# Kernel optimization log

Hardware: AMD Instinct MI355X
Metric: run time of the kernel (lower is better)

Reference implementation:

```python
"""Hybrid decoder trunk (YOCO-style dual path).

Layers 0..N_A-1: short gated convolution mixer + squared-ReLU MLP + per-layer embedding.
The residual stream after layer N_A-1 produces ONE shared K/V. Layers N_A..DEPTH-1:
differential attention (own queries, shared K/V, shared T5 relative bias) + squared-ReLU MLP
+ per-layer embedding. Final RMSNorm.

Inputs:  x (BATCH, SEQ, D_MODEL), p (DEPTH, BATCH, SEQ, PLE_DIM), parameters.
Output:  (BATCH, SEQ, D_MODEL).
"""
import math
import jax, jax.numpy as jnp
from jax import lax


D_MODEL = 1024
BATCH = 2
SEQ = 8192
DEPTH = 4

N_A = DEPTH // 2
N_B = DEPTH - N_A
N_HEADS = 8
HEAD_DIM = D_MODEL // N_HEADS // 2
V_HEAD_DIM = 2 * HEAD_DIM
QK_WIDTH = N_HEADS * 2 * HEAD_DIM
V_WIDTH = N_HEADS * V_HEAD_DIM
D_FF = 4 * D_MODEL
PLE_DIM = 256
CONV_WIDTH = 3
NUM_BUCKETS = 32
MAX_DISTANCE = 128
Q_BLOCK = 128
EPS = 1e-6


def rmsnorm(x, g):
    xf = x.astype(jnp.float32)
    y = xf * lax.rsqrt(jnp.mean(xf * xf, axis=-1, keepdims=True) + EPS)
    return (y * g.astype(jnp.float32)).astype(x.dtype)


def t5_causal_bucket(rel):
    n = jnp.maximum(-rel, 0)
    max_exact = NUM_BUCKETS // 2
    nf = jnp.maximum(n, 1).astype(jnp.float32)
    large = max_exact + (jnp.log(nf / max_exact) / math.log(MAX_DISTANCE / max_exact)
                         * (NUM_BUCKETS - max_exact)).astype(jnp.int32)
    large = jnp.minimum(large, NUM_BUCKETS - 1)
    return jnp.where(n < max_exact, n, large)


def short_conv_mixer(h, w_in, w_conv, w_out):
    bcz = h @ w_in
    b, c, z = jnp.split(bcz, 3, axis=-1)
    u = lax.conv_general_dilated(
        c * z, w_conv[:, None, :], window_strides=(1,),
        padding=[(CONV_WIDTH - 1, 0)],
        dimension_numbers=('NWC', 'WIO', 'NWC'),
        feature_group_count=D_MODEL)
    return (b * u) @ w_out


def squared_relu_mlp(h, w1, w2):
    return jnp.square(jax.nn.relu(h @ w1)) @ w2


def shared_kv(x, g_kv, w_k, w_v):
    bsz, seq, _ = x.shape
    h = rmsnorm(x, g_kv)
    k = (h @ w_k).reshape(bsz, seq, N_HEADS, 2, HEAD_DIM).transpose(0, 2, 3, 1, 4)
    v = (h @ w_v).reshape(bsz, seq, N_HEADS, V_HEAD_DIM).transpose(0, 2, 1, 3)
    return k, v


def diff_attention(h, k, v, w_q, lq1, lk1, lq2, lk2, g_subln, w_o, rel_bias, lambda_init):
    bsz, seq, _ = h.shape
    nb = seq // Q_BLOCK
    q = (h @ w_q).reshape(bsz, nb, Q_BLOCK, N_HEADS, 2, HEAD_DIM).transpose(1, 0, 3, 4, 2, 5)
    f32 = jnp.float32
    lam = (jnp.exp(jnp.sum(lq1.astype(f32) * lk1.astype(f32)))
           - jnp.exp(jnp.sum(lq2.astype(f32) * lk2.astype(f32))) + lambda_init)
    kpos = jnp.arange(seq, dtype=jnp.int32)
    scale = HEAD_DIM ** -0.5

    def block(args):
        q_blk, blk = args
        qpos = blk * Q_BLOCK + jnp.arange(Q_BLOCK, dtype=jnp.int32)
        rel = kpos[None, :] - qpos[:, None]
        bias = rel_bias[t5_causal_bucket(rel)].astype(f32).transpose(2, 0, 1)
        logits = jnp.einsum('bhmqd,bhmkd->bhmqk', q_blk, k).astype(f32) * scale + bias[None, :, None]
        logits = jnp.where(rel <= 0, logits, -jnp.inf)
        probs = jax.nn.softmax(logits, axis=-1)
        attn = probs[:, :, 0] - lam * probs[:, :, 1]
        return jnp.einsum('bhqk,bhkd->bhqd', attn.astype(v.dtype), v)

    o = lax.map(block, (q, jnp.arange(nb, dtype=jnp.int32)))
    o = o.transpose(1, 0, 3, 2, 4).reshape(bsz, seq, N_HEADS, V_HEAD_DIM)
    o = rmsnorm(o, g_subln) * (1.0 - lambda_init)
    return o.reshape(bsz, seq, V_WIDTH) @ w_o


def setup_inputs(seed: int = 0) -> dict:
    key = jax.random.key(seed)
    ks = jax.random.split(key, 24)

    def nrm(k, shape, scale):
        return jax.random.normal(k, shape, jnp.float32) * scale

    def gain(k, shape):
        return 1.0 + 0.02 * jax.random.normal(k, shape, jnp.float32)

    return {
        'x': nrm(ks[0], (BATCH, SEQ, D_MODEL), 1.0),
        'p': nrm(ks[1], (DEPTH, BATCH, SEQ, PLE_DIM), 1.0),
        'g_mix': gain(ks[2], (DEPTH, D_MODEL)),
        'w_conv_in': nrm(ks[3], (N_A, D_MODEL, 3 * D_MODEL), D_MODEL ** -0.5),
        'w_conv': nrm(ks[4], (N_A, CONV_WIDTH, D_MODEL), CONV_WIDTH ** -0.5),
        'w_conv_out': nrm(ks[5], (N_A, D_MODEL, D_MODEL), D_MODEL ** -0.5),
        'g_kv': gain(ks[6], (D_MODEL,)),
        'w_k': nrm(ks[7], (D_MODEL, QK_WIDTH), D_MODEL ** -0.5),
        'w_v': nrm(ks[8], (D_MODEL, V_WIDTH), D_MODEL ** -0.5),
        'w_q': nrm(ks[9], (N_B, D_MODEL, QK_WIDTH), D_MODEL ** -0.5),
        'lam_q1': nrm(ks[10], (N_B, HEAD_DIM), 0.1),
        'lam_k1': nrm(ks[11], (N_B, HEAD_DIM), 0.1),
        'lam_q2': nrm(ks[12], (N_B, HEAD_DIM), 0.1),
        'lam_k2': nrm(ks[13], (N_B, HEAD_DIM), 0.1),
        'g_subln': gain(ks[14], (N_B, V_HEAD_DIM)),
        'w_o': nrm(ks[15], (N_B, V_WIDTH, D_MODEL), V_WIDTH ** -0.5),
        'rel_bias': nrm(ks[16], (NUM_BUCKETS, N_HEADS), 0.1),
        'g_ffn': gain(ks[17], (DEPTH, D_MODEL)),
        'w_mlp_in': nrm(ks[18], (DEPTH, D_MODEL, D_FF), D_MODEL ** -0.5),
        'w_mlp_out': nrm(ks[19], (DEPTH, D_FF, D_MODEL), D_FF ** -0.5),
        'g_ple': gain(ks[20], (DEPTH, D_MODEL)),
        'w_ple_gate': nrm(ks[21], (DEPTH, D_MODEL, D_MODEL), D_MODEL ** -0.5),
        'w_ple_proj': nrm(ks[22], (DEPTH, PLE_DIM, D_MODEL), PLE_DIM ** -0.5),
        'g_final': gain(ks[23], (D_MODEL,)),
    }


def reference(x, p, g_mix, w_conv_in, w_conv, w_conv_out, g_kv, w_k, w_v, w_q,
              lam_q1, lam_k1, lam_q2, lam_k2, g_subln, w_o, rel_bias,
              g_ffn, w_mlp_in, w_mlp_out, g_ple, w_ple_gate, w_ple_proj, g_final):
    k = None
    v = None
    for layer in range(DEPTH):
        if layer < N_A:
            h = rmsnorm(x, g_mix[layer])
            x = x + short_conv_mixer(h, w_conv_in[layer], w_conv[layer], w_conv_out[layer])
        else:
            if layer == N_A:
                k, v = shared_kv(x, g_kv, w_k, w_v)
            j = layer - N_A
            lambda_init = 0.8 - 0.6 * math.exp(-0.3 * layer)
            h = rmsnorm(x, g_mix[layer])
            x = x + diff_attention(h, k, v, w_q[j], lam_q1[j], lam_k1[j], lam_q2[j], lam_k2[j],
                                   g_subln[j], w_o[j], rel_bias, lambda_init)
        x = x + squared_relu_mlp(rmsnorm(x, g_ffn[layer]), w_mlp_in[layer], w_mlp_out[layer])
        gate = jax.nn.sigmoid(rmsnorm(x, g_ple[layer]) @ w_ple_gate[layer])
        x = x + gate * (p[layer] @ w_ple_proj[layer])
    return rmsnorm(x, g_final)
```

## Files before the change

### kernel.hip

```cpp
#include <hip/hip_runtime.h>
#include <hip/hip_cooperative_groups.h>
#include <cstdio>
#include <cstdint>
namespace cg = cooperative_groups;
#include <hip/hip_bf16.h>
#include <cmath>
namespace pg8 {
#define PG8_LAS __attribute__((address_space(3)))
typedef unsigned short bf16_t;
typedef short bf16x8 __attribute__((ext_vector_type(8)));
typedef float f32x4 __attribute__((ext_vector_type(4)));
typedef unsigned u32x4 __attribute__((ext_vector_type(4)));
constexpr int BM = 256, BK = 64, HALF = 128, HTB = HALF * BK * 2  , STAGE_BYTES = 8 * HTB, NXCD = 8, WGM = 8;

__host__ __device__ __forceinline__ int lds_byte(int r, int c) { const int st = (r >> 4) * 2 + (c >> 5), rr = r & 15, cc = c & 31, ob = rr * 64 + cc * 2; return st * 1024 + (ob ^ (((ob >> 9) & 1) << 5)); }
__host__ __device__ __forceinline__ void stage_rc(int b, int& R, int& C) { const int st = b / 1024, sb = b % 1024, swz = sb ^ (((sb >> 9) & 1) << 5); R = (st >> 1) * 16 + swz / 64; C = (st & 1) * 32 + (swz % 64) / 2; }
__host__ __device__ __forceinline__ int perm32(int rho) { const int n = rho >> 4, i = rho & 15; return 8 * (i >> 2) + 4 * n + (i & 3); }

struct Unit { int pm, pn; };
struct Gemm { const bf16_t* A; const bf16_t* Bt; int M, N, K; };

struct StaticOrder {
    int nM, nN, nwg, G, c;
    __host__ __device__ void init(int M, int N, int G_, int c_) { nM = M / BM; nN = N / BM; nwg = nM * nN; G = G_; c = c_; }
// ... 310 lines not shown
  const bf16*Kh=K+rowbase*DM+qkcol,*Vh=V+rowbase*DM+vcol;
  const unsigned lds0=(unsigned)(uintptr_t)shm;
  float*wsf=(float*)(shm+LDS_WS)+wid*64;
  const bf16*ksrc=Kh+(long)lane*DM+wid*8;
  const bf16*vsrc=Vh+(long)(16*(wid&3)+(lane>>2))*DM+(wid>>2)*32+(lane&3)*8;
  const unsigned kdst=lds0+LDS_K+wid*1024, vdst=lds0+LDS_V+wid*1024;
  #define DMA_K(t,slot) glds16(ksrc+(long)(t)*KVBLK*DM,(unsigned)__builtin_amdgcn_readfirstlane(kdst+(slot)))
  #define DMA_V(t,slot) glds16(vsrc+(long)(t)*KVBLK*DM,(unsigned)__builtin_amdgcn_readfirstlane(vdst+(slot)))
  const int vb0=(int)(lds0+LDS_V)+((lane>>4)&1)*32+(lane&3)*8+(4*hi+((lane&15)>>2))*64;
  const char*Kbase=shm+LDS_K; bf16x8 kf[8];
  const lds_cptr shm3=(lds_cptr)shm; const lds_cptr kp0=shm3+LDS_K+hi*1024+r32*16; const lds_cptr vp0=shm3+LDS_V+((lane>>4)&1)*32+(lane&3)*8+(4*hi+((lane&15)>>2))*64;
  const int NT=(q0+QB)/KVBLK;
  DMA_K(0,0);DMA_V(0,0);DMA_K(1,SLOTB);
  bf16x8 qr[4];
  #pragma unroll
  for(int d0=0;d0<4;++d0)qr[d0]=*reinterpret_cast<const bf16x8*>(&Qw[(long)r32*DM+d0*16+hi*8]);
  float mhat=0.f,l_reg=0.f;f32x16 o[2];o[0]=f32x16{};o[1]=f32x16{};
  const int qrel=wid*QBLK+r32;
  #define CMASK(P0,P1,t) do{int jb_=(t)-(NT-4); if(jb_>=-2)cmask(P0,P1,jb_,qrel,hi,dtab);}while(0)
  bool resc=false;
  #define START(P0,P1) do{ const float rm=rowmax(P0,P1); resc=false; \
    { const float dl=rm; mhat=fadd_s(mhat,dl); \
      _Pragma("unroll") for(int r=0;r<16;++r){P0[r]=fsub_s(P0[r],dl);P1[r]=fsub_s(P1[r],dl);} } \
    _Pragma("unroll") for(int r=0;r<16;++r)P0[r]=__builtin_amdgcn_exp2f(P0[r]); }while(0)
  #define RESC() do{ if(resc){ asm volatile("s_waitcnt lgkmcnt(0)":::"memory"); \
      _Pragma("unroll") for(int d_=0;d_<2;++d_) _Pragma("unroll") for(int r=0;r<16;++r)o[d_][r]*=wsf[crow(r,hi)]; } }while(0)
  f32x16 pA0,pA1,pB0,pB1;
  int sl_prev=0,sl_cur=0,sl_next=SLOTB;
  #define ROT() do{sl_prev=sl_cur;sl_cur=sl_next;sl_next=(sl_next==(NSLOT-1)*SLOTB)?0:sl_next+SLOTB;}while(0)
  DMA_K(2,2*SLOTB);
  WAIT_BAR(3);
  qkt(pA0,pA1,Kbase,qr,r32,hi);asm volatile("s_nop 15\n\ts_nop 7":"+v"(pA0),"+v"(pA1));CMASK(pA0,pA1,0);
  START(pA0,pA1);
  _Pragma("unroll") for(int r=0;r<16;++r)pA1[r]=__builtin_amdgcn_exp2f(pA1[r]);
  WAIT_BAR(0);
  DMA_K(3,0);DMA_V(1,SLOTB);
  ROT();
  kload8(kf,kp0+sl_cur);
  WAIT_BAR(2);
  s16x4 vlo[8],vhi[8]; u32x4 pw0,pw1,pw2,pw3; const f32x16 Z16=f32x16{};
  #define PKW(P,B) cvtpk_s(P[B],P[B+1])
  #define PAF(k) __builtin_bit_cast(bf16x8,pw##k)
  #define VFR(i) (bf16x8){vlo[i][0],vlo[i][1],vlo[i][2],vlo[i][3],vhi[i][0],vhi[i][1],vhi[i][2],vhi[i][3]}
  #define PIN(x) asm volatile("":"+v"(x))
  #define MX3(a,b,c) __builtin_fmaxf(__builtin_fmaxf((a),(b)),(c))
  #define GAPA(MF,A0,A1,A2,A3,W0,W1,PW) do{ MF; sacc+=A0; sacc+=A1; sacc+=A2; sacc+=A3; PIN(sacc); W0; W1; PIN(PW); SBAR(); }while(0)
  #define EX(v) __builtin_amdgcn_exp2f(v)
  #define GAPB(MF,X,B) do{ MF; X[B]=EX(X[B]-mhat); X[B+1]=EX(X[B+1]-mhat); X[B+2]=EX(X[B+2]-mhat); X[B+3]=EX(X[B+3]-mhat); PIN(X); SBAR(); }while(0)
  #define VRD(i) do{ vlo[i]=vtr(vp_+(((i)>>2)*4096+((i)&3)*1024)); vhi[i]=vtr(vp_+(((i)>>2)*4096+((i)&3)*1024+512)); }while(0)
  #define KRD(G,j) do{ if(G){ kload2(kf,kp0+sl_next,j); SBAR(); } }while(0)
  #define STEP(C0,C1,P0,P1,t,GK,GV,GL) do{ SBAR(); \
    const lds_cptr vp_=vp0+sl_prev; \
    VRD(0); SBAR(); float sacc=(P0[0]+P0[1]); \
    GAPA(C0=__builtin_amdgcn_mfma_f32_32x32x16_bf16(kf[0],qr[0],Z16,0,0,0), P0[2],P0[3],P0[4],P0[5],     pw0[0]=PKW(P0,0), pw0[1]=PKW(P0,2), pw0); \
    VRD(4); SBAR(); GAPA(C1=__builtin_amdgcn_mfma_f32_32x32x16_bf16(kf[1],qr[0],Z16,0,0,0), P0[6],P0[7],P0[8],P0[9],     pw0[2]=PKW(P0,4), pw0[3]=PKW(P0,6), pw0); \
    VRD(1); SBAR(); GAPA(C0=__builtin_amdgcn_mfma_f32_32x32x16_bf16(kf[2],qr[1],C0,0,0,0),   P0[10],P0[11],P0[12],P0[13], pw1[0]=PKW(P0,8), pw1[1]=PKW(P0,10), pw1); \
    VRD(5); SBAR(); GAPA(C1=__builtin_amdgcn_mfma_f32_32x32x16_bf16(kf[3],qr[1],C1,0,0,0),   P0[14],P0[15],P1[0],P1[1],   pw1[2]=PKW(P0,12),pw1[3]=PKW(P0,14), pw1); \
    VRD(2); SBAR(); GAPA(C0=__builtin_amdgcn_mfma_f32_32x32x16_bf16(kf[4],qr[2],C0,0,0,0),   P1[2],P1[3],P1[4],P1[5],     pw2[0]=PKW(P1,0), pw2[1]=PKW(P1,2), pw2); \
    VRD(6); SBAR(); GAPA(C1=__builtin_amdgcn_mfma_f32_32x32x16_bf16(kf[5],qr[2],C1,0,0,0),   P1[6],P1[7],P1[8],P1[9],     pw2[2]=PKW(P1,4), pw2[3]=PKW(P1,6), pw2); \
    VRD(3); SBAR(); GAPA(C0=__builtin_amdgcn_mfma_f32_32x32x16_bf16(kf[6],qr[3],C0,0,0,0),   P1[10],P1[11],P1[12],P1[13], pw3[0]=PKW(P1,8), pw3[1]=PKW(P1,10), pw3); \
    VRD(7); SBAR(); GAPA(C1=__builtin_amdgcn_mfma_f32_32x32x16_bf16(kf[7],qr[3],C1,0,0,0),   P1[14],P1[15],0.f,0.f,       pw3[2]=PKW(P1,12),pw3[3]=PKW(P1,14), pw3); \
    l_reg+=sacc; \
    if(GK){DMA_K((t)+3,sl_cur);} if(GV){DMA_V((t)+1,sl_next);} \
    CMASK(C0,C1,t); \
    { float a=MX3(C0[0],C0[1],C1[0]),b=MX3(C0[2],C0[3],C1[1]); a=MX3(a,C1[2],C1[3]); \
      _Pragma("unroll") for(int r=4;r<16;r+=4){a=MX3(a,C0[r],C0[r+1]);b=MX3(b,C0[r+2],C0[r+3]);a=MX3(a,C1[r],C1[r+1]);b=MX3(b,C1[r+2],C1[r+3]);} \
      float rm=__builtin_fmaxf(a,b); { auto rr=__builtin_amdgcn_permlane32_swap(__float_as_uint(rm),__float_as_uint(rm),false,false); rm=__builtin_fmaxf(__uint_as_float(rr[0]),__uint_as_float(rr[1])); } \
      rm-=mhat; resc=false; \
      if(__builtin_expect(__any(rm>(float)THRL),0)){ const float dl=__builtin_fmaxf(rm,0.f); mhat+=dl; \
        const float f=__builtin_amdgcn_exp2f(-dl); l_reg*=f; if(hi==0)wsf[r32]=f; resc=true; } } \
    SBAR(); \
    GAPB(o[0]=__builtin_amdgcn_mfma_f32_32x32x16_bf16(PAF(0),VFR(0),o[0],0,0,0), C0,0); \
    GAPB(o[1]=__builtin_amdgcn_mfma_f32_32x32x16_bf16(PAF(0),VFR(4),o[1],0,0,0), C0,4); \
    KRD(GL,0); GAPB(o[0]=__builtin_amdgcn_mfma_f32_32x32x16_bf16(PAF(1),VFR(1),o[0],0,0,0), C0,8); \
    KRD(GL,1); GAPB(o[1]=__builtin_amdgcn_mfma_f32_32x32x16_bf16(PAF(1),VFR(5),o[1],0,0,0), C0,12); \
    KRD(GL,2); GAPB(o[0]=__builtin_amdgcn_mfma_f32_32x32x16_bf16(PAF(2),VFR(2),o[0],0,0,0), C1,0); \
    KRD(GL,3); GAPB(o[1]=__builtin_amdgcn_mfma_f32_32x32x16_bf16(PAF(2),VFR(6),o[1],0,0,0), C1,4); \
    GAPB(o[0]=__builtin_amdgcn_mfma_f32_32x32x16_bf16(PAF(3),VFR(3),o[0],0,0,0), C1,8); \
    GAPB(o[1]=__builtin_amdgcn_mfma_f32_32x32x16_bf16(PAF(3),VFR(7),o[1],0,0,0), C1,12); \
    }while(0)
  int t=1;
  #undef CMASK
  #define CMASK(P0,P1,t) do{}while(0)
  for(;t+7<NT;t+=2){
    STEP(pB0,pB1,pA0,pA1,t,true,true,true);     WAIT_BAR(2); RESC(); ROT();
    STEP(pA0,pA1,pB0,pB1,t+1,true,true,true);   WAIT_BAR(2); RESC(); ROT();
  }
  #undef CMASK
  #define CMASK(P0,P1,t) do{int jb_=(t)-(NT-4); if(jb_>=-2)cmask(P0,P1,jb_,qrel,hi,dtab);}while(0)
  #define ENDW(tt) do{ if((tt)+3<NT){WAIT_BAR(2);} else if((tt)+2<NT){WAIT_BAR(1);} else {WAIT_BAR(0);} }while(0)
  for(;t+1<NT;t+=2){
    STEP(pB0,pB1,pA0,pA1,t,(t+3<NT),(t+1<NT),(t+1<NT));       ENDW(t);   RESC(); ROT();
    STEP(pA0,pA1,pB0,pB1,t+1,(t+4<NT),(t+2<NT),(t+2<NT));     ENDW(t+1); RESC(); ROT();
  }
  STEP(pB0,pB1,pA0,pA1,NT-1,false,false,false); RESC();
  { float sacc=pB0[0]+pB0[1]; _Pragma("unroll") for(int r=2;r<16;++r)sacc+=pB0[r]; _Pragma("unroll") for(int r=0;r<16;++r)sacc+=pB1[r]; l_reg+=sacc;
    pw0=(u32x4){PKW(pB0,0),PKW(pB0,2),PKW(pB0,4),PKW(pB0,6)};pw1=(u32x4){PKW(pB0,8),PKW(pB0,10),PKW(pB0,12),PKW(pB0,14)};pw2=(u32x4){PKW(pB1,0),PKW(pB1,2),PKW(pB1,4),PKW(pB1,6)};pw3=(u32x4){PKW(pB1,8),PKW(pB1,10),PKW(pB1,12),PKW(pB1,14)};
    SBAR(); pv(o,vb0+sl_cur,PAF(0),PAF(1),PAF(2),PAF(3)); }
  #undef PKW
  #undef PAF
  #undef VFR
  #undef PIN
  #undef MX3
  #undef GAPA
  #undef GAPB
  #undef EX
  #undef VRD
  #undef KRD
  #undef STEP
  #undef ENDW
  {auto rr=__builtin_amdgcn_permlane32_swap(__float_as_uint(l_reg),__float_as_uint(l_reg),false,false);l_reg=__uint_as_float(rr[0])+__uint_as_float(rr[1]);}
  if(hi==0)wsf[32+r32]=l_reg;asm volatile("s_waitcnt lgkmcnt(0)":::"memory");
  float rli[16];
  #pragma unroll
  for(int r=0;r<16;++r)rli[r]=__builtin_amdgcn_rcpf(wsf[32+crow(r,hi)]);
  bf16*Ow=O+(rowbase+q0+wid*QBLK)*DM+vcol;
  { bf16*stg=(bf16*)(shm+LDS_OST)+wid*2048;
    #pragma unroll
    for(int r=0;r<16;++r){const int orow=crow(r,hi);
      #pragma unroll
      for(int d0=0;d0<2;++d0)stg[orow*64+d0*32+r32]=__float2bfloat16(o[d0][r]*rli[r]);}
    asm volatile("s_waitcnt lgkmcnt(0)":::"memory");
    #pragma unroll
    for(int i=0;i<4;++i){const int row=i*8+(lane>>3),ch=lane&7; const u32x4 v=*(const u32x4*)(stg+row*64+ch*8); ATTN_STORE16(Ow+(long)row*DM+ch*8,v);} }
  asm volatile("s_waitcnt lgkmcnt(0)\n\ts_barrier":::"memory");
  #undef DMA_K
  #undef DMA_V
  #undef CMASK
  #undef START
  #undef RESC
  #undef ROT
}
constexpr int ATTN_LDS_BYTES=LDS_BYTES;
template<int THRL=8> __device__ __forceinline__ void attn_phase(char*lds,const bf16*Q,const bf16*K,const bf16*V,bf16*O0,bf16*O1,int vcu,lds_cfptr dtab){
  const int s=vcu&7, bhp=vcu>>3, b=bhp>>4, hp=bhp&15, h=hp>>1, m=hp&1;
  bf16*O=m?O1:O0;
  for(int i=0;i<8;++i){ const int qi=i>>1, vh=i&1; const int qb=(qi==0)?s:(qi==1)?15-s:(qi==2)?16+s:31-s;
    attn_unit<THRL>(b,hp*64,h*128+vh*64,qb,Q,K,V,O,lds,dtab); }
}
#undef SBAR
#undef WAIT_BAR
}
constexpr int NWAVES = 8;
constexpr int BATCH = 2, SEQ = 8192, DM = 1024, FF = 4096, PLE = 256, DEPTH = 4, NA = 2;
constexpr int M = BATCH * SEQ;
constexpr size_t MiB = 1u << 20;
constexpr size_t WS_S0 = 0, WS_S1 = 1 * MiB, WS_W = 2 * MiB;
constexpr size_t LB_MLPIN = 0, LB_MLPOUT = 8 * MiB, LB_GATE = 16 * MiB, LB_PROJ = 18 * MiB, LB_PB = 18 * MiB + MiB / 2, LB_COMMON = 26 * MiB + MiB / 2;
constexpr size_t LA_WIN = LB_COMMON, LA_WOUT = LB_COMMON + 6 * MiB, LA_SIZE = LB_COMMON + 8 * MiB;
constexpr size_t WS_LB0 = WS_W + 2 * LA_SIZE;
constexpr size_t WS_WQKV2 = WS_LB0 + 2 * LB_COMMON, WS_WQ3 = WS_WQKV2 + 6 * MiB, WS_WO = WS_WQ3 + 2 * MiB;
constexpr size_t WS_X = WS_WO + 4 * MiB, WS_R = WS_X + 32 * MiB, WS_END = WS_R + 128 * MiB;
constexpr size_t WS_K = WS_W, WS_V = WS_W + 32 * MiB;
static_assert(WS_V + 32 * MiB <= WS_LB0, "K | V overlay must stay inside the short-conv layers' blocks");
constexpr size_t R_BCZ = 0, R_GB = 96 * MiB, R_Q = 0, R_O0 = 32 * MiB, R_O1 = 64 * MiB, R_ON = 96 * MiB, R_HMID = 0, R_PP = 0, R_T = 96 * MiB;
__host__ __device__ constexpr size_t layer_base(int l) { return l < NA ? WS_W + (size_t)l * LA_SIZE : WS_LB0 + (size_t)(l - NA) * LB_COMMON; }

constexpr int RING_OFF = 0, RING_BYTES = 131072, MISC_OFF = RING_BYTES + 320, LDS_BYTES = 147456;

#define GAS __attribute__((address_space(1)))
#define LAS __attribute__((address_space(3)))
typedef unsigned short bf16;
typedef unsigned v4u __attribute__((ext_vector_type(4)));
typedef unsigned v2u __attribute__((ext_vector_type(2)));
typedef float f32x4 __attribute__((ext_vector_type(4)));
#define LDS_WAIT() asm volatile("s_waitcnt lgkmcnt(0)" ::: "memory")
__device__ __forceinline__ unsigned f2bf(float f) { unsigned u = __builtin_bit_cast(unsigned, f); return (u + 0x7fffu + ((u >> 16) & 1u)) >> 16; }
__device__ __forceinline__ unsigned pk2(float lo, float hi) { return f2bf(lo) | (f2bf(hi) << 16); }
__device__ __forceinline__ float bflo(unsigned w) { return __uint_as_float(w << 16); }
__device__ __forceinline__ float bfhi(unsigned w) { return __uint_as_float(w & 0xffff0000u); }
__device__ __forceinline__ float wave_sum(float v) {
#pragma unroll
    for (int o = 1; o < 64; o <<= 1) v += __shfl_xor(v, o);
    return v;
}
__device__ __forceinline__ void p0_transpose_item(const float* W, int K, int N, bf16* WT, int row_off, const float* gs, int gmask, float cs, LAS float* scr, int item, int lane) {
    const int nblk = N / 32, kb = item / nblk, nb = item % nblk, k0 = 64 * kb, n0 = 32 * nb;
#pragma unroll 8
    for (int i = 0; i < 32; ++i) { const int kk = 2 * i + (lane >> 5); const float sc = gs ? gs[(k0 + kk) & gmask] * cs : 1.0f;
        scr[kk * 33 + (lane & 31)] = W[(size_t)(k0 + kk) * N + n0 + (lane & 31)] * sc; }
    LDS_WAIT(); asm volatile("" ::: "memory");
    const int c = lane & 7;
#pragma unroll
    for (int j = 0; j < 4; ++j) { const int n = (lane >> 3) + 8 * j; const LAS float* s = scr + (8 * c) * 33 + n;
        v4u o; o.x = pk2(s[0 * 33], s[1 * 33]); o.y = pk2(s[2 * 33], s[3 * 33]); o.z = pk2(s[4 * 33], s[5 * 33]); o.w = pk2(s[6 * 33], s[7 * 33]);
        *(GAS v4u*)(WT + (size_t)(row_off + n0 + n) * K + k0 + 8 * c) = o; }
    LDS_WAIT(); asm volatile("" ::: "memory");
}

struct Args { const float* in[24]; float* out; unsigned char* ws; float lam_init[2]; float one_minus[2]; };
static_assert(sizeof(Args) == 24 * 8 + 8 + 8 + 16, "Args has no padding");

__global__ void __launch_bounds__(NWAVES * 64, 2) yoco_fwd(Args args) {
    extern __shared__ __attribute__((aligned(16))) unsigned char lds[];
    cg::grid_group grid = cg::this_grid();
    LAS unsigned char* L = (LAS unsigned char*)lds;
#define FRESH_IDS() int tid_ = threadIdx.x; asm volatile("" : "+v"(tid_)); const int tid = tid_, lane = tid & 63, wave = __builtin_amdgcn_readfirstlane(tid >> 6); const int gw = vcu * NWAVES + wave; (void)lane; (void)gw
    const int G = gridDim.x, bx = blockIdx.x; const int vcu = (G % 8 == 0) ? (bx % 8) * (G / 8) + bx / 8 : bx;
    const int NGW = G * NWAVES;
    unsigned char* ws = args.ws;
    float* const xres = args.out;
    bf16* const X = (bf16*)(ws + WS_X); bf16* const T = (bf16*)(ws + WS_R + R_T);
    unsigned char* const R = ws + WS_R;

    {
        FRESH_IDS();
        LAS float* scr = (LAS float*)(L + RING_OFF + wave * 16384);
        int ibase = 0;
#define CONVW(Wp, Kd, Nd, WTp, ROWOFF, GSp, GMASK, CS) do { const int n_ = ((Kd) / 64) * ((Nd) / 32); int i0_ = (gw - ibase) % NGW; if (i0_ < 0) i0_ += NGW; \
        for (int it_ = i0_; it_ < n_; it_ += NGW) p0_transpose_item((Wp), (Kd), (Nd), (bf16*)(WTp), (ROWOFF), (GSp), (GMASK), (CS), scr, it_, lane); ibase = (ibase + n_) % NGW; } while (0)
        for (int l = 0; l < DEPTH; ++l) {
            unsigned char* lb = ws + layer_base(l);
            CONVW(args.in[18] + (size_t)l * DM * FF, DM, FF, lb + LB_MLPIN, 0, args.in[17] + l * DM, DM - 1, 1.0f);
            CONVW(args.in[19] + (size_t)l * FF * DM, FF, DM, lb + LB_MLPOUT, 0, (const float*)nullptr, 0, 1.0f);
            CONVW(args.in[21] + (size_t)l * DM * DM, DM, DM, lb + LB_GATE, 0, args.in[20] + l * DM, DM - 1, 1.0f);
            CONVW(args.in[22] + (size_t)l * PLE * DM, PLE, DM, lb + LB_PROJ, 0, (const float*)nullptr, 0, 1.0f);
            if (l < NA) {
                CONVW(args.in[3] + (size_t)l * DM * 3 * DM, DM, 3 * DM, lb + LA_WIN, 0, args.in[2] + l * DM, DM - 1, 1.0f);
                CONVW(args.in[5] + (size_t)l * DM * DM, DM, DM, lb + LA_WOUT, 0, (const float*)nullptr, 0, 1.0f);
            } else {
                const int j = l - NA;
                CONVW(args.in[9] + (size_t)j * DM * DM, DM, DM, ws + (j == 0 ? WS_WQKV2 : WS_WQ3), 0, args.in[2] + l * DM, DM - 1, 1.0f);
                CONVW(args.in[15] + (size_t)j * DM * DM, DM, DM, ws + WS_WO + (size_t)j * 2 * MiB, 0, args.in[14] + j * 128, 127, args.one_minus[j]);
            }
        }
        CONVW(args.in[7], DM, DM, ws + WS_WQKV2, 1024, args.in[6], DM - 1, 1.0f);
        CONVW(args.in[8], DM, DM, ws + WS_WQKV2, 2048, args.in[6], DM - 1, 1.0f);
#undef CONVW
        { const int n4 = DEPTH * M * PLE / 4, per = M * PLE / 4;
          for (int i = gw * 64 + lane; i < n4; i += NGW * 64) { const int l = i / per, r = i - l * per; const f32x4 v = ((const GAS f32x4*)args.in[1])[i];
              v2u o; o.x = pk2(v[0], v[1]); o.y = pk2(v[2], v[3]); ((GAS v2u*)(ws + layer_base(l) + LB_PB))[r] = o; } }
        { float* S0 = (float*)(ws + WS_S0);
          for (int m = gw; m < M; m += NGW) { const GAS f32x4* xr = (const GAS f32x4*)(args.in[0] + (size_t)m * DM) + lane; f32x4 v[4]; float s = 0.f;
#pragma unroll
              for (int j = 0; j < 4; ++j) { v[j] = xr[64 * j]; s += (v[j][0] * v[j][0] + v[j][1] * v[j][1]) + (v[j][2] * v[j][2] + v[j][3] * v[j][3]); }
              s = wave_sum(s);
              GAS v2u* o8 = (GAS v2u*)(T + (size_t)m * DM) + lane;
#pragma unroll
              for (int j = 0; j < 4; ++j) { v2u o; o.x = pk2(v[j][0], v[j][1]); o.y = pk2(v[j][2], v[j][3]); o8[64 * j] = o; }
              if (lane < 16) S0[(size_t)m * 16 + lane] = (lane == 0) ? s : 0.f; } }
    }
    grid.sync();

    for (int l = 0; l < DEPTH; ++l) {
        unsigned char* const lb = ws + layer_base(l);
        float* const Sp = (float*)(ws + ((l & 1) ? WS_S1 : WS_S0)); float* const Sq = (float*)(ws + ((l & 1) ? WS_S0 : WS_S1));
        const float* const xin_first = (l == 0) ? args.in[0] : (const float*)xres;
        const bool convl = l < NA; const int j = l - NA;
        {
            const int N1 = convl ? 3 * DM : (l == NA ? 3 * DM : DM);
            const bf16* B1 = (const bf16*)(convl ? lb + LA_WIN : (l == NA ? ws + WS_WQKV2 : ws + WS_WQ3));
            pg8::Gemm g{T, B1, M, N1, DM}; pg8::StaticOrder S; S.init(M, N1, G, bx);
            pg8::EpiScaleBf16<0> E{(bf16*)(R + R_BCZ), (bf16*)(ws + WS_K), (bf16*)(ws + WS_V), convl ? 3 * DM : DM, Sp, convl ? 0 : DM, convl ? 0 : DM, attn_body::C2};
            pg8::gemm_phase<pg8::EpiScaleBf16<0>, pg8::StaticOrder, PG8_ALIGN, PG8_SP2>(L + RING_OFF, g, S, E);
        }
        grid.sync();
        const bf16* A2; const bf16* B2;
        if (convl) {
            FRESH_IDS();
            const bf16* bcz = (const bf16*)(R + R_BCZ); bf16* gb = (bf16*)(R + R_GB); const float* wc = args.in[4] + (size_t)l * 3 * DM;
            for (int it = vcu * 512 + tid; it < (M / 16) * 128; it += G * 512) {
                const int c0 = (it & 127) * 8, row0 = (it >> 7) * 16;
                float w0[8], w1[8], w2[8], m2[8], m1[8];
                { const f32x4 a = *(const f32x4*)(wc + c0), b = *(const f32x4*)(wc + c0 + 4), c = *(const f32x4*)(wc + DM + c0), d = *(const f32x4*)(wc + DM + c0 + 4), e = *(const f32x4*)(wc + 2 * DM + c0), f = *(const f32x4*)(wc + 2 * DM + c0 + 4);
#pragma unroll
                  for (int q = 0; q < 4; ++q) { w0[q] = a[q]; w0[4 + q] = b[q]; w1[q] = c[q]; w1[4 + q] = d[q]; w2[q] = e[q]; w2[4 + q] = f[q]; } }
#pragma unroll
                for (int q = 0; q < 8; ++q) { m2[q] = 0.f; m1[q] = 0.f; }
                if ((row0 & (SEQ - 1)) != 0) {
                    const v4u ca = *(const v4u*)(bcz + (size_t)(row0 - 2) * 3 * DM + DM + c0), za = *(const v4u*)(bcz + (size_t)(row0 - 2) * 3 * DM + 2 * DM + c0);
                    const v4u cb = *(const v4u*)(bcz + (size_t)(row0 - 1) * 3 * DM + DM + c0), zb = *(const v4u*)(bcz + (size_t)(row0 - 1) * 3 * DM + 2 * DM + c0);
#pragma unroll
                    for (int q = 0; q < 4; ++q) { m2[2 * q] = bflo(ca[q]) * bflo(za[q]); m2[2 * q + 1] = bfhi(ca[q]) * bfhi(za[q]); m1[2 * q] = bflo(cb[q]) * bflo(zb[q]); m1[2 * q + 1] = bfhi(cb[q]) * bfhi(zb[q]); }
                }
#pragma unroll 4
                for (int r = 0; r < 16; ++r) {
                    const bf16* rp = bcz + (size_t)(row0 + r) * 3 * DM + c0;
                    const v4u bv = *(const v4u*)rp, cv = *(const v4u*)(rp + DM), zv = *(const v4u*)(rp + 2 * DM);
                    float o[8];
#pragma unroll
                    for (int q = 0; q < 4; ++q) {
                        const float cz0 = bflo(cv[q]) * bflo(zv[q]), cz1 = bfhi(cv[q]) * bfhi(zv[q]);
                        o[2 * q] = bflo(bv[q]) * (w0[2 * q] * m2[2 * q] + w1[2 * q] * m1[2 * q] + w2[2 * q] * cz0);
                        o[2 * q + 1] = bfhi(bv[q]) * (w0[2 * q + 1] * m2[2 * q + 1] + w1[2 * q + 1] * m1[2 * q + 1] + w2[2 * q + 1] * cz1);
                        m2[2 * q] = m1[2 * q]; m2[2 * q + 1] = m1[2 * q + 1]; m1[2 * q] = cz0; m1[2 * q + 1] = cz1;
                    }
                    v4u ov; ov.x = pk2(o[0], o[1]); ov.y = pk2(o[2], o[3]); ov.z = pk2(o[4], o[5]); ov.w = pk2(o[6], o[7]);
                    *(v4u*)(gb + (size_t)(row0 + r) * DM + c0) = ov;
                }
            }
            grid.sync();
            A2 = gb; B2 = (const bf16*)(lb + LA_WOUT);
        } else {
            LAS float* dtab = (LAS float*)(L + MISC_OFF + 128);
            { FRESH_IDS(); const int h = ((vcu >> 3) & 15) >> 1; const float* rb = args.in[16];
              if (tid < 128) { const int n = tid; int bk = n;
                  if (n >= 16) bk = 16 + (n >= 19) + (n >= 21) + (n >= 24) + (n >= 27) + (n >= 31) + (n >= 35) + (n >= 40) + (n >= 46) + (n >= 52) + (n >= 59) + (n >= 67) + (n >= 77) + (n >= 87) + (n >= 99) + (n >= 113);
                  dtab[n] = (rb[bk * 8 + h] - rb[31 * 8 + h]) * 1.4426950408889634f; }
              __syncthreads(); }
            attn_body::attn_phase<8>((char*)lds + RING_OFF, (const attn_body::bf16*)(R + R_Q), (const attn_body::bf16*)(ws + WS_K), (const attn_body::bf16*)(ws + WS_V),
                                     (attn_body::bf16*)(R + R_O0), (attn_body::bf16*)(R + R_O1), vcu, (attn_body::lds_cfptr)dtab);
            grid.sync();
            { FRESH_IDS(); float a = args.in[10][j * 64 + lane] * args.in[11][j * 64 + lane], b = args.in[12][j * 64 + lane] * args.in[13][j * 64 + lane];
              a = wave_sum(a); b = wave_sum(b); const float lam = expf(a) - expf(b) + args.lam_init[j];
              const bf16* O0 = (const bf16*)(R + R_O0); const bf16* O1 = (const bf16*)(R + R_O1); bf16* on = (bf16*)(R + R_ON);
              for (int m = gw; m < M; m += NGW) { const size_t off = (size_t)m * DM + lane * 16;
                  const v4u a0 = *(const v4u*)(O0 + off), a1 = *(const v4u*)(O0 + off + 8), b0 = *(const v4u*)(O1 + off), b1 = *(const v4u*)(O1 + off + 8);
                  float d[16]; float ss = 0.f;
#pragma unroll
                  for (int q = 0; q < 4; ++q) { d[2 * q] = bflo(a0[q]) - lam * bflo(b0[q]); d[2 * q + 1] = bfhi(a0[q]) - lam * bfhi(b0[q]); d[8 + 2 * q] = bflo(a1[q]) - lam * bflo(b1[q]); d[8 + 2 * q + 1] = bfhi(a1[q]) - lam * bfhi(b1[q]); }
#pragma unroll
                  for (int q = 0; q < 16; ++q) ss += d[q] * d[q];
                  ss += __shfl_xor(ss, 1); ss += __shfl_xor(ss, 2); ss += __shfl_xor(ss, 4);
                  const float r = 1.0f / sqrtf(ss * (1.0f / 128.0f) + 1e-6f);
                  v4u o0, o1;
#pragma unroll
                  for (int q = 0; q < 4; ++q) { o0[q] = pk2(d[2 * q] * r, d[2 * q + 1] * r); o1[q] = pk2(d[8 + 2 * q] * r, d[8 + 2 * q + 1] * r); }
                  *(v4u*)(on + off) = o0; *(v4u*)(on + off + 8) = o1; } }
            grid.sync();
            A2 = (const bf16*)(R + R_ON); B2 = (const bf16*)(ws + WS_WO + (size_t)j * 2 * MiB);
        }
        {
            pg8::Gemm g{A2, B2, M, DM, DM}; pg8::StaticOrder S; S.init(M, DM, G, bx);
            pg8::EpiResid E{xin_first, xres, X, Sq};
            pg8::gemm_phase<pg8::EpiResid, pg8::StaticOrder, PG8_ALIGN, PG8_SP2>(L + RING_OFF, g, S, E);
        }
        grid.sync();
        {
            pg8::Gemm g{X, (const bf16*)(lb + LB_MLPIN), M, FF, DM}; pg8::StaticOrder S; S.init(M, FF, G, bx);
            pg8::EpiScaleBf16<2> E{(bf16*)(R + R_HMID), nullptr, nullptr, FF, Sq, 0, 0, 1.0f};
            pg8::gemm_phase<pg8::EpiScaleBf16<2>, pg8::StaticOrder, PG8_ALIGN, PG8_SP2>(L + RING_OFF, g, S, E);
        }
        grid.sync();
        {
            pg8::Gemm g{(const bf16*)(R + R_HMID), (const bf16*)(lb + LB_MLPOUT), M, DM, FF}; pg8::StaticOrder S; S.init(M, DM, G, bx);
            pg8::EpiResid E{xres, xres, X, Sp};
            pg8::gemm_phase<pg8::EpiResid, pg8::StaticOrder, PG8_ALIGN, PG8_SP2>(L + RING_OFF, g, S, E);
        }
        grid.sync();
        {
            int kple = PLE; asm volatile("" : "+s"(kple));
            pg8::Gemm g{(const bf16*)(lb + LB_PB), (const bf16*)(lb + LB_PROJ), M, DM, kple}; pg8::StaticOrder S; S.init(M, DM, G, bx);
            pg8::EpiPlainBf16 E{(bf16*)(R + R_PP)};
            pg8::gemm_phase<pg8::EpiPlainBf16, pg8::StaticOrder, PG8_ALIGN, PG8_SP2>(L + RING_OFF, g, S, E);
        }
        {
            pg8::Gemm g{X, (const bf16*)(lb + LB_GATE), M, DM, DM}; pg8::StaticOrder S; S.init(M, DM, G, bx);
            pg8::EpiPle E{xres, xres, T, (const bf16*)(R + R_PP), Sp, Sq};
            pg8::gemm_phase<pg8::EpiPle, pg8::StaticOrder, PG8_ALIGN, PG8_SP2>(L + RING_OFF, g, S, E);
        }
        grid.sync();
    }
    { FRESH_IDS(); const float* gf = args.in[23];
      for (int m = gw; m < M; m += NGW) { GAS f32x4* xr = (GAS f32x4*)(xres + (size_t)m * DM) + lane; f32x4 v[4]; float s = 0.f;
#pragma unroll
          for (int j = 0; j < 4; ++j) { v[j] = xr[64 * j]; s += (v[j][0] * v[j][0] + v[j][1] * v[j][1]) + (v[j][2] * v[j][2] + v[j][3] * v[j][3]); }
          const float rs = 1.0f / sqrtf(wave_sum(s) * (1.0f / DM) + 1e-6f);
#pragma unroll
          for (int j = 0; j < 4; ++j) { const f32x4 gv = ((const GAS f32x4*)gf)[lane + 64 * j]; xr[64 * j] = v[j] * rs * gv; } } }
}

extern "C" void kernel_launch(void* const* d_in, const int* in_sizes, int n_in, void* d_out, int out_size, void* d_ws, size_t ws_size, hipStream_t stream) {
    static int grid = 0;
    if (grid == 0) {
        if (n_in != 24 || in_sizes[0] != M * DM || out_size != M * DM || ws_size < WS_END) { fprintf(stderr, "kernel_launch: unexpected shapes (n_in %d, in0 %d, out %d, ws %zu); nothing launched\n", n_in, n_in > 0 ? in_sizes[0] : -1, out_size, ws_size); grid = -1; return; }
        int dev = 0, cus = 0, per_cu = 0;
        if (hipGetDevice(&dev) != hipSuccess || hipDeviceGetAttribute(&cus, hipDeviceAttributeMultiprocessorCount, dev) != hipSuccess) { grid = -1; return; }
        if (hipFuncSetAttribute((const void*)yoco_fwd, hipFuncAttributeMaxDynamicSharedMemorySize, LDS_BYTES) != hipSuccess) { fprintf(stderr, "kernel_launch: hipFuncSetAttribute failed\n"); grid = -1; return; }
        if (hipOccupancyMaxActiveBlocksPerMultiprocessor(&per_cu, (const void*)yoco_fwd, NWAVES * 64, LDS_BYTES) != hipSuccess || per_cu < 1) { fprintf(stderr, "kernel_launch: occupancy query says %d blocks per CU\n", per_cu); per_cu = 1; }
        (void)hipGetLastError();
        grid = cus * per_cu;
        if (grid != 256) { fprintf(stderr, "kernel_launch: this kernel needs exactly 256 co-resident workgroups, got %d; nothing launched\n", grid); grid = -1; return; }
    }
    if (grid < 0) return;
    Args a{};
    for (int i = 0; i < 24; ++i) a.in[i] = (const float*)d_in[i];
    a.out = (float*)d_out; a.ws = (unsigned char*)d_ws;
    for (int j = 0; j < 2; ++j) { const float li = (float)(0.8 - 0.6 * exp(-0.3 * (double)(NA + j))); a.lam_init[j] = li; a.one_minus[j] = 1.0f - li; }
    void* kargs[] = {&a};
    const hipError_t e = hipLaunchCooperativeKernel((const void*)yoco_fwd, dim3(grid), dim3(NWAVES * 64), kargs, LDS_BYTES, stream);
    if (e != hipSuccess) fprintf(stderr, "kernel_launch: cooperative launch failed: %s\n", hipGetErrorString(e));
}
```

Before: 4.609 ms.

## Replace cooperative grid.sync with hierarchical per-XCD atomic barrier

Swaps every grid.sync inside the layer loop for a custom two-level barrier. Workgroups first arrive on a per-XCD counter, then one leader per XCD arrives on a top-level counter, and waiters spin on generation words. The aim is to cut the cost of grid-wide synchronisation by keeping most atomics local to an XCD and using sleep-based polling. It adds a hipMemsetAsync of the barrier region before each launch and a timeout escape path, and it risks memory-ordering bugs, since correctness rests on the hand-written release/acquire fences.

```diff
diff --git a/kernel.hip b/kernel.hip
--- a/kernel.hip
+++ b/kernel.hip
@@ -486,6 +486,7 @@
 constexpr size_t WS_WQKV2 = WS_LB0 + 2 * LB_COMMON, WS_WQ3 = WS_WQKV2 + 6 * MiB, WS_WO = WS_WQ3 + 2 * MiB;
 constexpr size_t WS_X = WS_WO + 4 * MiB, WS_R = WS_X + 32 * MiB, WS_END = WS_R + 128 * MiB;
 constexpr size_t WS_K = WS_W, WS_V = WS_W + 32 * MiB;
+constexpr size_t WS_BAR = WS_END, BAR_BYTES = 65536, WS_TOTAL = WS_END + BAR_BYTES;
 static_assert(WS_V + 32 * MiB <= WS_LB0, "K | V overlay must stay inside the short-conv layers' blocks");
 constexpr size_t R_BCZ = 0, R_GB = 96 * MiB, R_Q = 0, R_O0 = 32 * MiB, R_O1 = 64 * MiB, R_ON = 96 * MiB, R_HMID = 0, R_PP = 0, R_T = 96 * MiB;
 __host__ __device__ constexpr size_t layer_base(int l) { return l < NA ? WS_W + (size_t)l * LA_SIZE : WS_LB0 + (size_t)(l - NA) * LB_COMMON; }
@@ -522,6 +523,74 @@
     LDS_WAIT(); asm volatile("" ::: "memory");
 }
 
+#define XB_TMO      128
+#define XB_XCNT(j)  (256  + 64 * (j))
+#define XB_XSUB(j)  (1280 + 64 * (j))
+#define XB_XGEN(j)  (2304 + 64 * (j))
+#define XB_TOP      3328
+#define XB_TOPGEN   3392
+#define XCD_BAR_WORDS 3456
+#define XB_SPIN_CAP (1u << 18)
+
+__device__ __forceinline__ unsigned xb_ld(unsigned* p)              { return __hip_atomic_load(p, __ATOMIC_RELAXED, __HIP_MEMORY_SCOPE_AGENT); }
+__device__ __forceinline__ unsigned xb_add(unsigned* p, unsigned v) { return __hip_atomic_fetch_add(p, v, __ATOMIC_RELAXED, __HIP_MEMORY_SCOPE_AGENT); }
+__device__ __forceinline__ unsigned xb_xcc_id() { return (unsigned)__builtin_amdgcn_s_getreg((3 << 11) | 20) & 0xFu; }
+#define XB_SPIN(cond, bar) do { unsigned _sp = 0; while (cond) { __builtin_amdgcn_s_sleep(1); \
+    if ((++_sp & 255u) == 0u) { if (xb_ld(&(bar)[XB_TMO])) break; if (_sp > XB_SPIN_CAP) { atomicAdd(&(bar)[XB_TMO], 1u); break; } } } } while (0)
+
+struct XcdBarrier {
+    unsigned* bar; unsigned x;
+    volatile LAS unsigned* st;
+};
+
+__device__ __forceinline__ XcdBarrier xcd_barrier_post(unsigned* bar, volatile LAS unsigned* st) {
+    XcdBarrier b; b.bar = bar; b.x = xb_xcc_id(); b.st = st;
+    if (threadIdx.x == 0) (void)xb_add(&bar[XB_XCNT(b.x)], 1u);
+    return b;
+}
+__device__ __forceinline__ void xcd_barrier_complete(unsigned* bar, unsigned x, unsigned& nloc, unsigned& nx) {
+    const unsigned G = gridDim.x * gridDim.y * gridDim.z;
+    unsigned sum, cnt, mine, sp = 0u;
+    for (;;) {
+        sum = 0u; cnt = 0u; mine = 0u;
+#pragma unroll
+        for (unsigned j = 0; j < 16; ++j) { const unsigned c = xb_ld(&bar[XB_XCNT(j)]); sum += c; cnt += (c > 0u) ? 1u : 0u; mine = (j == x) ? c : mine; }
+        if (sum == G) break;
+        __builtin_amdgcn_s_sleep(1);
+        if ((++sp & 255u) == 0u) { if (xb_ld(&bar[XB_TMO])) break; if (sp > XB_SPIN_CAP) { atomicAdd(&bar[XB_TMO], 1u); break; } }
+    }
+    nloc = mine > 0u ? mine : 1u; nx = cnt > 0u ? cnt : 1u;
+}
+
+__device__ __forceinline__ void xcd_barrier(const XcdBarrier& b) {
+    asm volatile("s_waitcnt vmcnt(0)" ::: "memory");
+    __syncthreads();
+    if (threadIdx.x == 0) {
+        unsigned* bar = b.bar;
+        __builtin_amdgcn_s_waitcnt(0);
+        unsigned nloc = b.st[0], nx = b.st[1];
+        if (nloc == 0u) { xcd_barrier_complete(bar, b.x, nloc, nx); b.st[0] = nloc; b.st[1] = nx; }
+        const unsigned old = xb_add(&bar[XB_XSUB(b.x)], 1u);
+        const unsigned gen = old / nloc;
+        if (old + 1u == (gen + 1u) * nloc) {
+            __builtin_amdgcn_fence(__ATOMIC_RELEASE, "agent");
+            asm volatile("s_waitcnt vmcnt(0)" ::: "memory");
+            const unsigned og = xb_add(&bar[XB_TOP], 1u);
+            const unsigned tg = og / nx;
+            if (og + 1u == (tg + 1u) * nx) xb_add(&bar[XB_TOPGEN], 1u);
+            else XB_SPIN(xb_ld(&bar[XB_TOPGEN]) == tg, bar);
+            __builtin_amdgcn_fence(__ATOMIC_ACQUIRE, "agent");
+            xb_add(&bar[XB_XGEN(b.x)], 1u);
+            asm volatile("s_waitcnt vmcnt(0)" ::: "memory");
+        } else {
+            XB_SPIN(xb_ld(&bar[XB_XGEN(b.x)]) == gen, bar);
+            __builtin_amdgcn_fence(__ATOMIC_ACQUIRE, "agent");
+            asm volatile("s_waitcnt vmcnt(0)" ::: "memory");
+        }
+    }
+    __syncthreads();
+}
+
 struct Args { const float* in[24]; float* out; unsigned char* ws; float lam_init[2]; float one_minus[2]; };
 static_assert(sizeof(Args) == 24 * 8 + 8 + 8 + 16, "Args has no padding");
 
@@ -532,6 +601,10 @@
 #define FRESH_IDS() int tid_ = threadIdx.x; asm volatile("" : "+v"(tid_)); const int tid = tid_, lane = tid & 63, wave = __builtin_amdgcn_readfirstlane(tid >> 6); const int gw = vcu * NWAVES + wave; (void)lane; (void)gw
     const int G = gridDim.x, bx = blockIdx.x; const int vcu = (G % 8 == 0) ? (bx % 8) * (G / 8) + bx / 8 : bx;
     const int NGW = G * NWAVES;
+    { int t0 = threadIdx.x; if (t0 < 32) ((LAS unsigned*)(L + MISC_OFF))[t0] = 0u; }
+    __syncthreads();
+    const XcdBarrier xbar = xcd_barrier_post((unsigned*)(args.ws + WS_BAR), (volatile LAS unsigned*)(L + MISC_OFF) + 8);
+#define SEAM() xcd_barrier(xbar)
     unsigned char* ws = args.ws;
     float* const xres = args.out;
     bf16* const X = (bf16*)(ws + WS_X); bf16* const T = (bf16*)(ws + WS_R + R_T);
@@ -588,7 +661,7 @@
             pg8::EpiScaleBf16<0> E{(bf16*)(R + R_BCZ), (bf16*)(ws + WS_K), (bf16*)(ws + WS_V), convl ? 3 * DM : DM, Sp, convl ? 0 : DM, convl ? 0 : DM, attn_body::C2};
             pg8::gemm_phase<pg8::EpiScaleBf16<0>, pg8::StaticOrder, PG8_ALIGN, PG8_SP2>(L + RING_OFF, g, S, E);
         }
-        grid.sync();
+        SEAM();
         const bf16* A2; const bf16* B2;
         if (convl) {
             FRESH_IDS();
@@ -623,7 +696,7 @@
                     *(v4u*)(gb + (size_t)(row0 + r) * DM + c0) = ov;
                 }
             }
-            grid.sync();
+            SEAM();
             A2 = gb; B2 = (const bf16*)(lb + LA_WOUT);
         } else {
             LAS float* dtab = (LAS float*)(L + MISC_OFF + 128);
@@ -634,7 +707,7 @@
               __syncthreads(); }
             attn_body::attn_phase<8>((char*)lds + RING_OFF, (const attn_body::bf16*)(R + R_Q), (const attn_body::bf16*)(ws + WS_K), (const attn_body::bf16*)(ws + WS_V),
                                      (attn_body::bf16*)(R + R_O0), (attn_body::bf16*)(R + R_O1), vcu, (attn_body::lds_cfptr)dtab);
-            grid.sync();
+            SEAM();
             { FRESH_IDS(); float a = args.in[10][j * 64 + lane] * args.in[11][j * 64 + lane], b = args.in[12][j * 64 + lane] * args.in[13][j * 64 + lane];
               a = wave_sum(a); b = wave_sum(b); const float lam = expf(a) - expf(b) + args.lam_init[j];
               const bf16* O0 = (const bf16*)(R + R_O0); const bf16* O1 = (const bf16*)(R + R_O1); bf16* on = (bf16*)(R + R_ON);
@@ -651,7 +724,7 @@
 #pragma unroll
                   for (int q = 0; q < 4; ++q) { o0[q] = pk2(d[2 * q] * r, d[2 * q + 1] * r); o1[q] = pk2(d[8 + 2 * q] * r, d[8 + 2 * q + 1] * r); }
                   *(v4u*)(on + off) = o0; *(v4u*)(on + off + 8) = o1; } }
-            grid.sync();
+            SEAM();
             A2 = (const bf16*)(R + R_ON); B2 = (const bf16*)(ws + WS_WO + (size_t)j * 2 * MiB);
         }
         {
@@ -659,19 +732,19 @@
             pg8::EpiResid E{xin_first, xres, X, Sq};
             pg8::gemm_phase<pg8::EpiResid, pg8::StaticOrder, PG8_ALIGN, PG8_SP2>(L + RING_OFF, g, S, E);
         }
-        grid.sync();
+        SEAM();
         {
             pg8::Gemm g{X, (const bf16*)(lb + LB_MLPIN), M, FF, DM}; pg8::StaticOrder S; S.init(M, FF, G, bx);
             pg8::EpiScaleBf16<2> E{(bf16*)(R + R_HMID), nullptr, nullptr, FF, Sq, 0, 0, 1.0f};
             pg8::gemm_phase<pg8::EpiScaleBf16<2>, pg8::StaticOrder, PG8_ALIGN, PG8_SP2>(L + RING_OFF, g, S, E);
         }
-        grid.sync();
+        SEAM();
         {
             pg8::Gemm g{(const bf16*)(R + R_HMID), (const bf16*)(lb + LB_MLPOUT), M, DM, FF}; pg8::StaticOrder S; S.init(M, DM, G, bx);
             pg8::EpiResid E{xres, xres, X, Sp};
             pg8::gemm_phase<pg8::EpiResid, pg8::StaticOrder, PG8_ALIGN, PG8_SP2>(L + RING_OFF, g, S, E);
         }
-        grid.sync();
+        SEAM();
         {
             int kple = PLE; asm volatile("" : "+s"(kple));
             pg8::Gemm g{(const bf16*)(lb + LB_PB), (const bf16*)(lb + LB_PROJ), M, DM, kple}; pg8::StaticOrder S; S.init(M, DM, G, bx);
@@ -683,7 +756,7 @@
             pg8::EpiPle E{xres, xres, T, (const bf16*)(R + R_PP), Sp, Sq};
             pg8::gemm_phase<pg8::EpiPle, pg8::StaticOrder, PG8_ALIGN, PG8_SP2>(L + RING_OFF, g, S, E);
         }
-        grid.sync();
+        SEAM();
     }
     { FRESH_IDS(); const float* gf = args.in[23];
       for (int m = gw; m < M; m += NGW) { GAS f32x4* xr = (GAS f32x4*)(xres + (size_t)m * DM) + lane; f32x4 v[4]; float s = 0.f;
@@ -697,7 +770,7 @@
 extern "C" void kernel_launch(void* const* d_in, const int* in_sizes, int n_in, void* d_out, int out_size, void* d_ws, size_t ws_size, hipStream_t stream) {
     static int grid = 0;
     if (grid == 0) {
-        if (n_in != 24 || in_sizes[0] != M * DM || out_size != M * DM || ws_size < WS_END) { fprintf(stderr, "kernel_launch: unexpected shapes (n_in %d, in0 %d, out %d, ws %zu); nothing launched\n", n_in, n_in > 0 ? in_sizes[0] : -1, out_size, ws_size); grid = -1; return; }
+        if (n_in != 24 || in_sizes[0] != M * DM || out_size != M * DM || ws_size < WS_TOTAL) { fprintf(stderr, "kernel_launch: unexpected shapes (n_in %d, in0 %d, out %d, ws %zu); nothing launched\n", n_in, n_in > 0 ? in_sizes[0] : -1, out_size, ws_size); grid = -1; return; }
         int dev = 0, cus = 0, per_cu = 0;
         if (hipGetDevice(&dev) != hipSuccess || hipDeviceGetAttribute(&cus, hipDeviceAttributeMultiprocessorCount, dev) != hipSuccess) { grid = -1; return; }
         if (hipFuncSetAttribute((const void*)yoco_fwd, hipFuncAttributeMaxDynamicSharedMemorySize, LDS_BYTES) != hipSuccess) { fprintf(stderr, "kernel_launch: hipFuncSetAttribute failed\n"); grid = -1; return; }
@@ -707,6 +780,7 @@
         if (grid != 256) { fprintf(stderr, "kernel_launch: this kernel needs exactly 256 co-resident workgroups, got %d; nothing launched\n", grid); grid = -1; return; }
     }
     if (grid < 0) return;
+    if (hipMemsetAsync((char*)d_ws + WS_BAR, 0, BAR_BYTES, stream) != hipSuccess) { fprintf(stderr, "kernel_launch: hipMemsetAsync failed\n"); return; }
     Args a{};
     for (int i = 0; i < 24; ++i) a.in[i] = (const float*)d_in[i];
     a.out = (float*)d_out; a.ws = (unsigned char*)d_ws;
```

After: 4.103 ms. 1.12x faster.
